# Kernel optimization log

Hardware: AMD Instinct MI355X
Metric: run time of the kernel (lower is better)

The kernel has to match this reference:

```python
"""Hybrid YOCO-style decoder trunk: RWKV-7 time-mixing layers (self-decoder half) followed by
MoBA block-sparse attention layers (cross-decoder half) that all read ONE shared K/V produced
from the residual stream after the last RWKV-7 layer (including its FFN). Every sub-layer is a
pre-RMSNorm, adaLN-modulated (shift/scale/gate from a per-sequence conditioning vector c)
residual branch. Channel mixer: dense SwiGLU. Softmax attention is NoPE with per-head QK RMS-norm.

Inputs:  x (BATCH, SEQ, D_MODEL) float32, c (BATCH, D_MODEL) float32, plus parameters.
Output:  (BATCH, SEQ, D_MODEL).
"""
import jax, jax.numpy as jnp
from jax import lax

D_MODEL = 1024
BATCH = 4
SEQ = 8192
DEPTH = 2

N_A_LAYERS = max(1, DEPTH // 2)
N_B_LAYERS = DEPTH - N_A_LAYERS
HEAD_DIM = 64
N_HEADS_A = D_MODEL // HEAD_DIM
N_HEADS_B = D_MODEL // HEAD_DIM
DECAY_LORA = 64
AAA_LORA = 64
GATE_LORA = 160
N_SHIFT_MIX = 6
FFN_HIDDEN = -(-8 * D_MODEL // (3 * 256)) * 256
MOBA_BLOCK = 256
MOBA_TOPK = 3
Q_CHUNK = 16
NORM_EPS = 1e-6
GN_EPS = 64e-5
L2_EPS = 1e-12


def rms_norm(x, g):
    xf = x.astype(jnp.float32)
    y = xf * lax.rsqrt(jnp.mean(xf * xf, axis=-1, keepdims=True) + NORM_EPS)
    return (y * g.astype(jnp.float32)).astype(x.dtype)


def ada_params(c, w, b, n):
    m = jax.nn.silu(c) @ w + b
    return jnp.split(m[:, None, :], n, axis=-1)


def swiglu(h, w_gate, w_up, w_down):
    return (jax.nn.silu(h @ w_gate) * (h @ w_up)) @ w_down


def _rwkv7_step(S, inp):
    r, w, k, v, a, b = inp
    sa = jnp.einsum('bhij,bhj->bhi', S, a)
    S = S * w[:, :, None, :] + sa[..., None] * b[:, :, None, :] + v[..., None] * k[:, :, None, :]
    y = jnp.einsum('bhij,bhj->bhi', S, r)
    return S, y


def rwkv7_time_mix(h, mu, w_rkv, w0, w1, w2, a0, a1, a2, g1, g2, k_k, k_a, r_k, lnx_g, lnx_b, w_o):
    B, T, D = h.shape
    H, N = N_HEADS_A, HEAD_DIM
    heads = lambda z: z.reshape(B, T, H, N)
    h_prev = jnp.pad(h, ((0, 0), (1, 0), (0, 0)))[:, :-1]
    xs = h[None] + (h_prev - h)[None] * mu[:, None, None, :]
    r, k, v = jnp.einsum('sbtd,sde->sbte', xs[:3], w_rkv)
    xw, xa, xg = xs[3], xs[4], xs[5]
    w = -jax.nn.softplus(-(w0 + jnp.tanh(xw @ w1) @ w2)) - 0.5
    a = jax.nn.sigmoid(a0 + (xa @ a1) @ a2)
    g = jax.nn.sigmoid(xg @ g1) @ g2
    kk = heads(k * k_k).astype(jnp.float32)
    kk = kk / jnp.maximum(jnp.sqrt(jnp.sum(kk * kk, axis=-1, keepdims=True)), L2_EPS)
    k = k * (1 + (a - 1) * k_a)
    decay = jnp.exp(-jnp.exp(w.astype(jnp.float32)))
    tm = lambda z: heads(z).astype(jnp.float32).transpose(1, 0, 2, 3)
    kk_t = kk.transpose(1, 0, 2, 3)
    seqs = (tm(r), tm(decay), tm(k), tm(v), -kk_t, kk_t * tm(a))
    S0 = jnp.zeros((B, H, N, N), jnp.float32)
    _, y = lax.scan(_rwkv7_step, S0, seqs)
    y = y.transpose(1, 0, 2, 3)
    mean = jnp.mean(y, axis=-1, keepdims=True)
    var = jnp.mean(jnp.square(y - mean), axis=-1, keepdims=True)
    yn = ((y - mean) * lax.rsqrt(var + GN_EPS)).reshape(B, T, D)
    yn = (yn * lnx_g.astype(jnp.float32) + lnx_b.astype(jnp.float32)).astype(h.dtype)
    bonus = jnp.sum(heads(r) * heads(k) * r_k, axis=-1, keepdims=True) * heads(v)
    return ((yn + bonus.reshape(B, T, D)) * g) @ w_o


def shared_kv(x, c, kv_norm_g, kv_w_ada, kv_b_ada, kv_w_k, kv_w_v, k_norm_g):
    B, T, D = x.shape
    H, HD = N_HEADS_B, HEAD_DIM
    shift, scale = ada_params(c, kv_w_ada, kv_b_ada, 2)
    h = rms_norm(x, kv_norm_g) * (1 + scale) + shift
    k = rms_norm((h @ kv_w_k).reshape(B, T, H, HD), k_norm_g)
    v = (h @ kv_w_v).reshape(B, T, H, HD)
    nb = -(-T // MOBA_BLOCK)
    pad = nb * MOBA_BLOCK - T
    to_blocks = lambda z: jnp.pad(z, ((0, 0), (0, pad), (0, 0), (0, 0))).reshape(
        B, nb, MOBA_BLOCK, H, HD).transpose(0, 3, 1, 2, 4)
    kb, vb = to_blocks(k), to_blocks(v)
    kmean = jnp.mean(kb.astype(jnp.float32), axis=3).astype(kb.dtype)
    return kb, vb, kmean


def moba_attention(h, w_q, q_norm_g, kb, vb, kmean, w_o):
    B, T, D = h.shape
    H, HD = N_HEADS_B, HEAD_DIM
    nb = kb.shape[2]
    topk = min(MOBA_TOPK, nb)
    nc = T // Q_CHUNK
    sm_scale = HEAD_DIM ** -0.5
    q = rms_norm((h @ w_q).reshape(B, T, H, HD), q_norm_g)
    q_chunks = q.reshape(B, nc, Q_CHUNK, H, HD).transpose(1, 0, 3, 2, 4)
    bi = jnp.arange(B)[:, None, None, None]
    hi = jnp.arange(H)[None, :, None, None]
    slot = jnp.arange(topk)
    blocks = jnp.arange(nb)
    key_off = jnp.arange(MOBA_BLOCK)
    q_off = jnp.arange(Q_CHUNK)

    def chunk(args):
        qc, ci = args
        t0 = ci * Q_CHUNK
        blk = t0 // MOBA_BLOCK
        gate = jnp.einsum('bhqd,bhnd->bhqn', qc, kmean).astype(jnp.float32)
        gate = jnp.where(blocks < blk, gate, -jnp.inf)
        _, idx = lax.top_k(gate, topk)
        k_sel = kb[bi, hi, idx]
        v_sel = vb[bi, hi, idx]
        s_sel = jnp.einsum('bhqd,bhqskd->bhqsk', qc, k_sel).astype(jnp.float32) * sm_scale
        s_sel = jnp.where((slot < blk)[:, None], s_sel, -jnp.inf)
        k_own = lax.dynamic_index_in_dim(kb, blk, axis=2, keepdims=False)
        v_own = lax.dynamic_index_in_dim(vb, blk, axis=2, keepdims=False)
        s_own = jnp.einsum('bhqd,bhkd->bhqk', qc, k_own).astype(jnp.float32) * sm_scale
        causal = (blk * MOBA_BLOCK + key_off)[None, :] <= (t0 + q_off)[:, None]
        s_own = jnp.where(causal, s_own, -jnp.inf)
        s = jnp.concatenate([s_sel.reshape(B, H, Q_CHUNK, topk * MOBA_BLOCK), s_own], axis=-1)
        p = jax.nn.softmax(s, axis=-1).astype(vb.dtype)
        p_sel = p[..., :topk * MOBA_BLOCK].reshape(B, H, Q_CHUNK, topk, MOBA_BLOCK)
        p_own = p[..., topk * MOBA_BLOCK:]
        return (jnp.einsum('bhqsk,bhqskd->bhqd', p_sel, v_sel)
                + jnp.einsum('bhqk,bhkd->bhqd', p_own, v_own))

    o = lax.map(chunk, (q_chunks, jnp.arange(nc)))
    o = o.transpose(1, 0, 3, 2, 4).reshape(B, T, D)
    return o @ w_o


def setup_inputs(seed: int = 0) -> dict:
    key = jax.random.key(seed)
    ks = iter(jax.random.split(key, 40))
    f32 = jnp.float32
    D, F, NA, NBL, HD = D_MODEL, FFN_HIDDEN, N_A_LAYERS, N_B_LAYERS, HEAD_DIM
    nrm = lambda shape, s: jax.random.normal(next(ks), shape, f32) * s
    uni = lambda shape, lo, hi: jax.random.uniform(next(ks), shape, f32, lo, hi)
    return {
        "x": nrm((BATCH, SEQ, D), 1.0),
        "c": nrm((BATCH, D), 1.0),
        "norm_g": 1.0 + nrm((DEPTH, 2, D), 0.1),
        "w_ada": nrm((DEPTH, 2, D, 3 * D), 0.5 * D ** -0.5),
        "b_ada": nrm((DEPTH, 2, 3 * D), 0.02),
        "rw_mu": uni((NA, N_SHIFT_MIX, D), 0.0, 1.0),
        "rw_w_rkv": nrm((NA, 3, D, D), D ** -0.5),
        "rw_w0": uni((NA, D), -6.0, 0.0),
        "rw_w1": nrm((NA, D, DECAY_LORA), D ** -0.5),
        "rw_w2": nrm((NA, DECAY_LORA, D), 0.5 * DECAY_LORA ** -0.5),
        "rw_a0": nrm((NA, D), 0.5),
        "rw_a1": nrm((NA, D, AAA_LORA), D ** -0.5),
        "rw_a2": nrm((NA, AAA_LORA, D), AAA_LORA ** -0.5),
        "rw_g1": nrm((NA, D, GATE_LORA), D ** -0.5),
        "rw_g2": nrm((NA, GATE_LORA, D), GATE_LORA ** -0.5),
        "rw_k_k": 0.85 + nrm((NA, D), 0.1),
        "rw_k_a": 1.0 + nrm((NA, D), 0.1),
        "rw_r_k": nrm((NA, N_HEADS_A, HD), 0.1),
        "rw_lnx_g": 1.0 + nrm((NA, D), 0.1),
        "rw_lnx_b": nrm((NA, D), 0.02),
        "rw_w_o": nrm((NA, D, D), D ** -0.5),
        "ffn_w_gate": nrm((DEPTH, D, F), D ** -0.5),
        "ffn_w_up": nrm((DEPTH, D, F), D ** -0.5),
        "ffn_w_down": nrm((DEPTH, F, D), F ** -0.5),
        "kv_norm_g": 1.0 + nrm((D,), 0.1),
        "kv_w_ada": nrm((D, 2 * D), 0.5 * D ** -0.5),
        "kv_b_ada": nrm((2 * D,), 0.02),
        "kv_w_k": nrm((D, D), D ** -0.5),
        "kv_w_v": nrm((D, D), D ** -0.5),
        "k_norm_g": 1.0 + nrm((HD,), 0.1),
        "mb_w_q": nrm((NBL, D, D), D ** -0.5),
        "mb_q_norm_g": 1.0 + nrm((NBL, HD), 0.1),
        "mb_w_o": nrm((NBL, D, D), D ** -0.5),
    }


def reference(x, c, norm_g, w_ada, b_ada, rw_mu, rw_w_rkv, rw_w0, rw_w1, rw_w2, rw_a0, rw_a1, rw_a2,
              rw_g1, rw_g2, rw_k_k, rw_k_a, rw_r_k, rw_lnx_g, rw_lnx_b, rw_w_o,
              ffn_w_gate, ffn_w_up, ffn_w_down, kv_norm_g, kv_w_ada, kv_b_ada, kv_w_k, kv_w_v,
              k_norm_g, mb_w_q, mb_q_norm_g, mb_w_o):
    kb = vb = kmean = None
    for i in range(DEPTH):
        shift, scale, gate = ada_params(c, w_ada[i, 0], b_ada[i, 0], 3)
        h = rms_norm(x, norm_g[i, 0]) * (1 + scale) + shift
        if i < N_A_LAYERS:
            j = i
            mix = rwkv7_time_mix(h, rw_mu[j], rw_w_rkv[j], rw_w0[j], rw_w1[j], rw_w2[j],
                                 rw_a0[j], rw_a1[j], rw_a2[j], rw_g1[j], rw_g2[j],
                                 rw_k_k[j], rw_k_a[j], rw_r_k[j], rw_lnx_g[j], rw_lnx_b[j], rw_w_o[j])
        else:
            j = i - N_A_LAYERS
            mix = moba_attention(h, mb_w_q[j], mb_q_norm_g[j], kb, vb, kmean, mb_w_o[j])
        x = x + gate * mix
        shift, scale, gate = ada_params(c, w_ada[i, 1], b_ada[i, 1], 3)
        h = rms_norm(x, norm_g[i, 1]) * (1 + scale) + shift
        x = x + gate * swiglu(h, ffn_w_gate[i], ffn_w_up[i], ffn_w_down[i])
        if i == N_A_LAYERS - 1:
            kb, vb, kmean = shared_kv(x, c, kv_norm_g, kv_w_ada, kv_b_ada, kv_w_k, kv_w_v, k_norm_g)
    return x
```

## Files before the change

kernel.hip:

```cpp
#include <hip/hip_runtime.h>
#include <hip/hip_cooperative_groups.h>
#include <cstdio>
namespace cg = cooperative_groups;

typedef unsigned short u16;
typedef __attribute__((ext_vector_type(8))) short bf16x8;
typedef __attribute__((ext_vector_type(4))) float f32x4;

#ifndef SINGLE_LAUNCH
#define SINGLE_LAUNCH 1
#endif

constexpr int NT = 512;
constexpr int NWV = 8;
constexpr int DM = 1024, NB = 4, TT = 8192, MT = NB * TT, FF = 2816, NH = 16;
constexpr int MODLD = 14336;
constexpr size_t MiB = 1u << 20;
constexpr size_t M1 = 1048576;

constexpr size_t WT_RKV = 0;
constexpr size_t WT_W1 = WT_RKV + 3 * M1;
constexpr size_t WT_A1 = WT_W1 + 256 * 1024;
constexpr size_t WT_G1 = WT_A1 + 256 * 1024;
constexpr size_t WT_W2 = WT_G1 + 256 * 1024;
constexpr size_t WT_A2 = WT_W2 + 256 * 1024;
constexpr size_t WT_G2 = WT_A2 + 256 * 1024;
constexpr size_t WT_WO = WT_G2 + 256 * 1024;
constexpr size_t WT_GU = WT_WO + M1;
constexpr size_t WT_DN = WT_GU + 2 * 5632 * 1024;
constexpr size_t WT_KVK = WT_DN + 2 * 1024 * 2816;
constexpr size_t WT_KVV = WT_KVK + M1;
constexpr size_t WT_Q = WT_KVV + M1;
constexpr size_t WT_MBO = WT_Q + M1;
constexpr size_t WT_END = WT_MBO + M1;
static_assert(WT_END * 2 <= 52 * MiB, "wt region");
constexpr size_t OFF_MOD = 52 * MiB;
constexpr size_t OFF_CNT = OFF_MOD + 4 * MODLD * 4;
constexpr size_t OFF_KMEAN = OFF_CNT + 2048 * 4;
constexpr size_t OFF_LSE = 53 * MiB;
constexpr size_t OFF_SLOT0 = 64 * MiB;
#define SLOT(i) (OFF_SLOT0 + (size_t)(i) * 64 * MiB)
#define DSLOT(p, i) ((unsigned char*)(p).out + (size_t)(i) * 64 * MiB)

constexpr int STG_LD = 132;
constexpr int STG_BYTES = 128 * STG_LD * 4;
constexpr int SMEM_BYTES = 2 * STG_BYTES + 256;

struct Params {
  const float* in[33];
  float* out;
  unsigned char* ws;
};

typedef __bf16 bf2v __attribute__((ext_vector_type(2)));
typedef float f2v __attribute__((ext_vector_type(2)));
__device__ __forceinline__ unsigned pack2(float a, float b) {
  f2v f = {a, b};
  bf2v r = __builtin_convertvector(f, bf2v);
  return __builtin_bit_cast(unsigned, r);
}
__device__ __forceinline__ u16 f2bf(float f) { return (u16)(pack2(f, 0.f) & 0xffffu); }
__device__ __forceinline__ float bf2f(u16 h) { return __uint_as_float(((unsigned)h) << 16); }
__device__ __forceinline__ float bflo(unsigned x) { return __uint_as_float(x << 16); }
__device__ __forceinline__ float bfhi(unsigned x) { return __uint_as_float(x & 0xffff0000u); }
__device__ __forceinline__ float frcp_(float x) { return __builtin_amdgcn_rcpf(x); }
__device__ __forceinline__ float sigmoidf_(float x) { return frcp_(1.f + __expf(-x)); }
__device__ __forceinline__ float siluf_(float x) { return x * frcp_(1.f + __expf(-x)); }
__device__ __forceinline__ float tanhf_(float x) { return 1.f - 2.f * frcp_(1.f + __expf(2.f * x)); }

template <int CTRL>
__device__ __forceinline__ float dppf(float x) {
  return __int_as_float(__builtin_amdgcn_update_dpp(0, __float_as_int(x), CTRL, 0xF, 0xF, true));
}
__device__ __forceinline__ float allreduce16(float x) {
  x += dppf<0xB1>(x);
  x += dppf<0x4E>(x);
  x += dppf<0x124>(x);
  x += dppf<0x128>(x);
  return x;
}
__device__ __forceinline__ float wave_sum(float x) {
#pragma unroll
  for (int o = 32; o >= 1; o >>= 1) x += __shfl_xor(x, o);
  return x;
}

__device__ __forceinline__ void unpack8(uint4 u, float* f) {
  f[0] = bflo(u.x); f[1] = bfhi(u.x); f[2] = bflo(u.y); f[3] = bfhi(u.y);
  f[4] = bflo(u.z); f[5] = bfhi(u.z); f[6] = bflo(u.w); f[7] = bfhi(u.w);
}
__device__ __forceinline__ uint4 pack8(const float* f) {
  uint4 o; o.x = pack2(f[0], f[1]); o.y = pack2(f[2], f[3]); o.z = pack2(f[4], f[5]); o.w = pack2(f[6], f[7]); return o;
}

struct TJob { const float* src; u16* dst; int K, N, Kp, Np, mode, which; };

__device__ __forceinline__ TJob get_job(const Params& p, int j) {
  u16* wt = (u16*)p.ws;
  TJob t;
// ... 220 lines not shown
    const float rt = first ? 0.f : rsqrtf(st * (1.f / DM) + 1e-6f);
    const float* mb = mod + (size_t)(row >> 13) * MODLD;
#pragma unroll
    for (int ch = 0; ch < 2; ++ch) {
      const int col = (lane + 64 * ch) * 8;
      float4 sh0 = *(const float4*)(mb + col), sh1 = *(const float4*)(mb + col + 4);
      float4 sc0 = *(const float4*)(mb + 1024 + col), sc1 = *(const float4*)(mb + 1024 + col + 4);
      float4 gm0 = *(const float4*)(g1 + col), gm1 = *(const float4*)(g1 + col + 4);
      const float gmv[8] = {gm0.x, gm0.y, gm0.z, gm0.w, gm1.x, gm1.y, gm1.z, gm1.w};
      const float sh[8] = {sh0.x, sh0.y, sh0.z, sh0.w, sh1.x, sh1.y, sh1.z, sh1.w};
      const float sc[8] = {sc0.x, sc0.y, sc0.z, sc0.w, sc1.x, sc1.y, sc1.z, sc1.w};
      const float xv[8] = {v[2 * ch].x, v[2 * ch].y, v[2 * ch].z, v[2 * ch].w, v[2 * ch + 1].x, v[2 * ch + 1].y, v[2 * ch + 1].z, v[2 * ch + 1].w};
      const float uv[8] = {u[2 * ch].x, u[2 * ch].y, u[2 * ch].z, u[2 * ch].w, u[2 * ch + 1].x, u[2 * ch + 1].y, u[2 * ch + 1].z, u[2 * ch + 1].w};
      float h[8], d[8];
#pragma unroll
      for (int e = 0; e < 8; ++e) {
        const float gg = gmv[e] * (1.f + sc[e]);
        h[e] = xv[e] * rs * gg + sh[e];
        const float q = first ? 0.f : (uv[e] * rt * gg + sh[e]);
        d[e] = q - h[e];
      }
#pragma unroll
      for (int s6 = 0; s6 < 6; ++s6) {
        float o[8];
#pragma unroll
        for (int e = 0; e < 8; ++e) o[e] = h[e] + d[e] * muv[s6][ch][e];
        *(uint4*)((u16*)(p.ws + SLOT(s6)) + (size_t)row * DM + col) = pack8(o);
      }
    }
#pragma unroll
    for (int i = 0; i < 4; ++i) { v[i] = vn[i]; u[i] = un[i]; }
  }
}

enum { EPI_BF16 = 0, EPI_TANH, EPI_SIG, EPI_DECAY, EPI_AK, EPI_RESID, EPI_SWIGLU, EPI_HEADNORM, EPI_VT };
struct Epi {
  u16* o16; float* o32; const float* res; const float* gate; int ldo;
  const float* v0; const float* v1; const float* v2;
  u16* kbuf; u16* kkbuf; u16* abbuf;
};

constexpr int G_BK = 64, G_HALF = 128, G_HT = G_HALF * G_BK;

__device__ __forceinline__ int lds_byte(int r, int c) {
  int st = (r >> 4) * 2 + (c >> 5), rr = r & 15, cc = c & 31, ob = rr * 64 + cc * 2;
  return st * 1024 + (ob ^ (((ob >> 9) & 1) << 5));
}
__device__ __forceinline__ void stage_rc(int b, int& R, int& C) {
  int st = b / 1024, sb = b % 1024, swz = sb ^ (((sb >> 9) & 1) << 5);
  R = (st >> 1) * 16 + swz / 64; C = (st & 1) * 32 + (swz % 64) / 2;
}

#define IS(x) ((((EPISET) >> (x)) & 1) && epi == (x))
template <int EPISET>
__device__ __forceinline__ void gemm_tile(const u16* __restrict__ A, const u16* __restrict__ Bt, const int K,
                                          const int brow, const int bcol, const int epi, const Epi& e, unsigned char* smem) {
  u16* shm = (u16*)smem;
#define SA(b, h) (shm + ((b) * 2 + (h)) * G_HT)
#define SB(b, h) (shm + (4 + (b) * 2 + (h)) * G_HT)
#define STAGE(P, BASE, br, kt) do { const char* _gb = (const char*)((BASE) + (long)(br) * K + (long)(kt) * G_BK); \
      __builtin_amdgcn_global_load_lds((const unsigned*)(_gb + (size_t)voff), \
        (__attribute__((address_space(3))) unsigned*)((char*)(P) + threadIdx.x * 16), 16, 0, 0); \
      __builtin_amdgcn_global_load_lds((const unsigned*)(_gb + (size_t)K * 128 + (size_t)voff), \
        (__attribute__((address_space(3))) unsigned*)((char*)(P) + threadIdx.x * 16 + 8192), 16, 0, 0); } while (0)
#define LDA(dst, b, h) for (int m = 0; m < 4; ++m) for (int k = 0; k < 2; ++k) \
    dst[m][k] = *reinterpret_cast<const bf16x8*>((char*)SA(b, h) + lds_byte(wr * 64 + m * 16 + fr, k * 32 + fq * 8))
#define LDB(dst, b, h) for (int n = 0; n < 2; ++n) for (int k = 0; k < 2; ++k) \
    dst[n][k] = *reinterpret_cast<const bf16x8*>((char*)SB(b, h) + lds_byte(wc * 32 + n * 16 + fr, k * 32 + fq * 8))
#define MMA(ai, bj, At_, Bt_) do { __builtin_amdgcn_s_setprio(1); \
    for (int m = 0; m < 4; ++m) for (int n = 0; n < 2; ++n) for (int k = 0; k < 2; ++k) \
      acc[ai][bj][m][n] = __builtin_amdgcn_mfma_f32_16x16x32_bf16(At_[m][k], Bt_[n][k], acc[ai][bj][m][n], 0, 0, 0); \
    __builtin_amdgcn_s_setprio(0); } while (0)
#define WAIT_V(n) asm volatile("s_waitcnt vmcnt(" #n ")" ::: "memory")
#define WAIT_L(n) asm volatile("s_waitcnt lgkmcnt(" #n ")" ::: "memory")
#define BAR __builtin_amdgcn_s_barrier()
#define SCHED __builtin_amdgcn_sched_barrier(0)
  const int tid = threadIdx.x;
  const int wid = tid >> 6, lane = tid & 63, wr = wid >> 2, wc = wid & 3, fr = lane & 15, fq = lane >> 4;
  f32x4 acc[2][2][4][2] = {};
  bf16x8 At[4][2], B0[2][2], B1[2][2];
  int nt = K / G_BK;
  asm volatile("" : "+s"(nt));
  unsigned voff;
  { int _r, _c; stage_rc(tid * 16, _r, _c); voff = (unsigned)(_r * K + _c) * 2u; }
  __syncthreads();
  STAGE(SB(0, 0), Bt, bcol, 0); STAGE(SA(0, 0), A, brow, 0);
  STAGE(SB(0, 1), Bt, bcol + G_HALF, 0); STAGE(SA(0, 1), A, brow + G_HALF, 0);
  if (wr == 1) BAR;
  WAIT_V(4); BAR;
  STAGE(SB(1, 0), Bt, bcol, 1); STAGE(SA(1, 0), A, brow, 1); STAGE(SB(1, 1), Bt, bcol + G_HALF, 1);
  WAIT_V(6); BAR;
#pragma unroll 1
  for (int t = 0; t < nt - 2; t += 2) {
    LDB(B0, 0, 0); SCHED; LDA(At, 0, 0); STAGE(SA(1, 1), A, brow + G_HALF, t + 1);
    WAIT_L(8); BAR; WAIT_L(0); MMA(0, 0, At, B0); BAR; SCHED;
    LDB(B1, 0, 1); STAGE(SB(0, 0), Bt, bcol, t + 2);
    BAR; WAIT_L(0); MMA(0, 1, At, B1); BAR;
    LDA(At, 0, 1); STAGE(SA(0, 0), A, brow, t + 2);
    BAR; WAIT_L(0); MMA(1, 0, At, B0); BAR; SCHED;
    STAGE(SB(0, 1), Bt, bcol + G_HALF, t + 2);
    WAIT_V(6); BAR; MMA(1, 1, At, B1); BAR;
    LDB(B0, 1, 0); SCHED; LDA(At, 1, 0); STAGE(SA(0, 1), A, brow + G_HALF, t + 2);
    WAIT_L(8); BAR; WAIT_L(0); MMA(0, 0, At, B0); BAR; SCHED;
    LDB(B1, 1, 1); STAGE(SB(1, 0), Bt, bcol, t + 3);
    BAR; WAIT_L(0); MMA(0, 1, At, B1); BAR;
    LDA(At, 1, 1); STAGE(SA(1, 0), A, brow, t + 3);
    BAR; WAIT_L(0); MMA(1, 0, At, B0); BAR; SCHED;
    STAGE(SB(1, 1), Bt, bcol + G_HALF, t + 3);
    WAIT_V(6); BAR; MMA(1, 1, At, B1); BAR;
  }
  { LDB(B0, 0, 0); LDA(At, 0, 0); STAGE(SA(1, 1), A, brow + G_HALF, nt - 1);
    BAR; WAIT_L(0); MMA(0, 0, At, B0); BAR;
    LDB(B1, 0, 1); BAR; WAIT_L(0); MMA(0, 1, At, B1); BAR;
    LDA(At, 0, 1); WAIT_V(4); BAR; WAIT_L(0); MMA(1, 0, At, B0); MMA(1, 1, At, B1); BAR; }
  { LDB(B0, 1, 0); LDA(At, 1, 0); WAIT_V(2); BAR; WAIT_L(0); MMA(0, 0, At, B0); BAR;
    LDB(B1, 1, 1); WAIT_V(0); BAR; WAIT_L(0); MMA(0, 1, At, B1); BAR;
    LDA(At, 1, 1); BAR; WAIT_L(0); MMA(1, 0, At, B0); MMA(1, 1, At, B1); BAR; }
  if (wr == 0) BAR;
#undef SA
#undef SB
#undef STAGE
#undef LDA
#undef LDB
#undef MMA
#undef WAIT_V
#undef WAIT_L
#undef BAR
#undef SCHED

  int tid_e;
  asm volatile("v_mov_b32 %0, %1" : "=v"(tid_e) : "v"(tid));
  const int wid_e = tid_e >> 6, lane_e = tid_e & 63, wr_e = wid_e >> 2, wc_e = wid_e & 3, fr_e = lane_e & 15, fq_e = lane_e >> 4;
#pragma unroll
  for (int ai = 0; ai < 2; ++ai)
#pragma unroll
    for (int bj = 0; bj < 2; ++bj) {
      float* stg = (float*)(smem + ((ai * 2 + bj) & 1) * STG_BYTES);
      if (IS(EPI_VT)) {
#pragma unroll
        for (int m = 0; m < 4; ++m)
#pragma unroll
          for (int n = 0; n < 2; ++n) {
            f32x4 a4 = acc[ai][bj][m][n];
            *(float4*)(stg + (wc_e * 32 + n * 16 + fr_e) * STG_LD + wr_e * 64 + m * 16 + fq_e * 4) = make_float4(a4[0], a4[1], a4[2], a4[3]);
          }
      } else {
#pragma unroll
        for (int m = 0; m < 4; ++m)
#pragma unroll
          for (int n = 0; n < 2; ++n)
#pragma unroll
            for (int j = 0; j < 4; ++j)
              stg[(wr_e * 64 + m * 16 + fq_e * 4 + j) * STG_LD + wc_e * 32 + n * 16 + fr_e] = acc[ai][bj][m][n][j];
      }
      __syncthreads();
      const int r0 = brow + ai * 128, c0 = bcol + bj * 128;
      if (IS(EPI_SWIGLU)) {
#pragma unroll
        for (int i = 0; i < 2; ++i) {
          const int item = tid_e + NT * i;
          const int row = item >> 3, o0 = (item & 7) * 8;
          const int gc = (o0 >> 4) * 32 + (o0 & 15);
          const float* sp = stg + row * STG_LD + gc;
          float4 g0 = *(const float4*)(sp), g1 = *(const float4*)(sp + 4);
          float4 u0 = *(const float4*)(sp + 16), u1 = *(const float4*)(sp + 20);
          float o[8] = {siluf_(g0.x) * u0.x, siluf_(g0.y) * u0.y, siluf_(g0.z) * u0.z, siluf_(g0.w) * u0.w,
                        siluf_(g1.x) * u1.x, siluf_(g1.y) * u1.y, siluf_(g1.z) * u1.z, siluf_(g1.w) * u1.w};
          *(uint4*)(e.o16 + (size_t)(r0 + row) * FF + (c0 >> 1) + o0) = pack8(o);
        }
      } else if (IS(EPI_VT)) {
#pragma unroll 1
        for (int i = 0; i < 4; ++i) {
          const int item = tid_e + NT * i;
          const int kg = item & 15, dl = item >> 4;
          const float* sp = stg + dl * STG_LD + kg * 8;
          float4 a = *(const float4*)sp, b4 = *(const float4*)(sp + 4);
          float o[8] = {a.x, a.y, a.z, a.w, b4.x, b4.y, b4.z, b4.w};
          const int tok = r0 + kg * 8;
          const int b = tok >> 13, t = tok & (TT - 1), nblk = t >> 8, key = t & 255;
          const int col = c0 + dl, h = col >> 6, d = col & 63;
          *(uint4*)(e.o16 + ((size_t)(((b * 16 + h) * 32 + nblk) * 64 + d)) * 256 + key) = pack8(o);
        }
      } else {
#pragma unroll 1
        for (int i = 0; i < 4; ++i) {
          const int row = (tid_e >> 4) + 32 * i, cg = tid_e & 15;
          const float* sp = stg + row * STG_LD + cg * 8;
          float4 a = *(const float4*)sp, b4 = *(const float4*)(sp + 4);
          float v[8] = {a.x, a.y, a.z, a.w, b4.x, b4.y, b4.z, b4.w};
          const int grow = r0 + row, gcol = c0 + cg * 8;
          if (IS(EPI_BF16) || IS(EPI_TANH) || IS(EPI_SIG)) {
#pragma unroll
            for (int q = 0; q < 8; ++q) {
              if (IS(EPI_TANH)) v[q] = tanhf_(v[q]);
              if (IS(EPI_SIG)) v[q] = sigmoidf_(v[q]);
            }
            *(uint4*)(e.o16 + (size_t)grow * e.ldo + gcol) = pack8(v);
          } else if (IS(EPI_DECAY)) {
            float4 w0a = *(const float4*)(e.v0 + gcol), w0b = *(const float4*)(e.v0 + gcol + 4);
            float w0[8] = {w0a.x, w0a.y, w0a.z, w0a.w, w0b.x, w0b.y, w0b.z, w0b.w};
            float o[8];
#pragma unroll
            for (int q = 0; q < 8; ++q) {
              o[q] = __expf(-0.60653066f * sigmoidf_(w0[q] + v[q]));
            }
            float* op = e.o32 + (size_t)grow * DM + gcol;
            *(float4*)op = make_float4(o[0], o[1], o[2], o[3]);
            *(float4*)(op + 4) = make_float4(o[4], o[5], o[6], o[7]);
          } else if (IS(EPI_AK)) {
            const size_t off = (size_t)grow * DM + gcol;
            float kv[8]; unpack8(*(const uint4*)(e.kbuf + off), kv);
            float4 t0 = *(const float4*)(e.v0 + gcol), t1 = *(const float4*)(e.v0 + gcol + 4);
            float a0[8] = {t0.x, t0.y, t0.z, t0.w, t1.x, t1.y, t1.z, t1.w};
            t0 = *(const float4*)(e.v1 + gcol); t1 = *(const float4*)(e.v1 + gcol + 4);
            float kkc[8] = {t0.x, t0.y, t0.z, t0.w, t1.x, t1.y, t1.z, t1.w};
            t0 = *(const float4*)(e.v2 + gcol); t1 = *(const float4*)(e.v2 + gcol + 4);
            float kac[8] = {t0.x, t0.y, t0.z, t0.w, t1.x, t1.y, t1.z, t1.w};
            float kkv[8], ss = 0.f;
#pragma unroll
            for (int q = 0; q < 8; ++q) { kkv[q] = kv[q] * kkc[q]; ss += kkv[q] * kkv[q]; }
            ss += __shfl_xor(ss, 1); ss += __shfl_xor(ss, 2); ss += __shfl_xor(ss, 4);
            const float inv = fminf(__builtin_amdgcn_rsqf(ss), 1e12f);
            float o1[8], o2[8], o3[8];
#pragma unroll
            for (int q = 0; q < 8; ++q) {
              const float aa = sigmoidf_(a0[q] + v[q]);
              const float kkn = kkv[q] * inv;
              o1[q] = kv[q] * (1.f + (aa - 1.f) * kac[q]);
              o2[q] = kkn;
              o3[q] = kkn * aa;
            }
            *(uint4*)(e.kbuf + off) = pack8(o1);
            *(uint4*)(e.kkbuf + off) = pack8(o2);
            *(uint4*)(e.abbuf + off) = pack8(o3);
          } else if (IS(EPI_RESID)) {
            const size_t off = (size_t)grow * DM + gcol;
            const float* gp = e.gate + (size_t)(grow >> 13) * MODLD + gcol;
            float rv[8];
            if (e.res) {
              float4 r0v = *(const float4*)(e.res + off), r1v = *(const float4*)(e.res + off + 4);
              rv[0] = r0v.x; rv[1] = r0v.y; rv[2] = r0v.z; rv[3] = r0v.w; rv[4] = r1v.x; rv[5] = r1v.y; rv[6] = r1v.z; rv[7] = r1v.w;
            } else {
              unpack8(*(const uint4*)(e.kbuf + off), rv);
            }
            float4 g0 = *(const float4*)gp, g1 = *(const float4*)(gp + 4);
            const float gg[8] = {g0.x, g0.y, g0.z, g0.w, g1.x, g1.y, g1.z, g1.w};
            float o[8];
#pragma unroll
            for (int q = 0; q < 8; ++q) o[q] = rv[q] + gg[q] * v[q];
            if (e.o32) {
              *(float4*)(e.o32 + off) = make_float4(o[0], o[1], o[2], o[3]);
              *(float4*)(e.o32 + off + 4) = make_float4(o[4], o[5], o[6], o[7]);
            } else {
              *(uint4*)(e.o16 + off) = pack8(o);
            }
          } else if (IS(EPI_HEADNORM)) {
            float ss = 0.f;
#pragma unroll
            for (int q = 0; q < 8; ++q) ss += v[q] * v[q];
            ss += __shfl_xor(ss, 1); ss += __shfl_xor(ss, 2); ss += __shfl_xor(ss, 4);
            const float rs = rsqrtf(ss * (1.f / 64.f) + 1e-6f);
            float4 t0 = *(const float4*)(e.v0 + (gcol & 63)), t1 = *(const float4*)(e.v0 + (gcol & 63) + 4);
            float gn[8] = {t0.x, t0.y, t0.z, t0.w, t1.x, t1.y, t1.z, t1.w};
#pragma unroll
            for (int q = 0; q < 8; ++q) v[q] = v[q] * rs * gn[q];
            *(uint4*)(e.o16 + (size_t)grow * DM + gcol) = pack8(v);
          }
        }
      }
    }
}

__device__ __forceinline__ int tile_remap(int i) {
  const int G = gridDim.x;
  const int b = i % G, r = i / G;
  const int per = G >> 3;
  return r * G + (b & 7) * per + (b >> 3);
}

typedef float v2f __attribute__((ext_vector_type(2)));
constexpr int SC_TC = 16;
constexpr int SC_BUF = 5 * SC_TC * 64 * 4 + SC_TC * 16 * 4;
struct ScanRegs { uint4 a, b; float4 d; uint2 v; };

__device__ __forceinline__ void phase_scan(const Params& p, unsigned char* smem) {
  if (blockIdx.x >= 256) return;
  const int sb = blockIdx.x, bh = sb & 63, rg = sb >> 6;
  const int b = bh >> 4, h = bh & 15;
  const size_t base = (size_t)b * TT * DM + h * 64;
  const u16* Rb = (const u16*)(p.ws + SLOT(6));
  const u16* Kb = (const u16*)DSLOT(p, 0);
  const u16* Vb = (const u16*)DSLOT(p, 1);
  const u16* KKb = (const u16*)(p.ws + SLOT(3));
  const u16* ABb = (const u16*)(p.ws + SLOT(4));
  const float* DECb = (const float*)(p.ws + SLOT(1));
  u16* Yb = (u16*)(p.ws + SLOT(0));
  if (threadIdx.x >= 256) {
    const int tid = threadIdx.x - 256;
    const int ls = (tid & 127) >> 3, lc8 = tid & 7, pair = tid >> 7;
    const u16* pa = (pair ? KKb : Rb) + base + (size_t)ls * DM + lc8 * 8;
    const u16* pb = (pair ? ABb : Kb) + base + (size_t)ls * DM + lc8 * 8;
    const float* pd = DECb + base + (size_t)(tid >> 4) * DM + (tid & 15) * 4;
    const u16* pv = Vb + base + (size_t)((tid & 63) >> 2) * DM + rg * 16 + (tid & 3) * 4;
    auto gload = [&](ScanRegs& R, int t0) {
      const size_t o = (size_t)t0 * DM;
      R.a = *(const uint4*)(pa + o);
      R.b = *(const uint4*)(pb + o);
      R.d = *(const float4*)(pd + o);
      R.v = *(const uint2*)(pv + o);
    };
    auto lstore = [&](const ScanRegs& R, int buf) {
      float* L = (float*)(smem + buf * SC_BUF);
      float* la = L + (pair ? 2 : 0) * (SC_TC * 64) + ls * 64 + lc8 * 8;
      float* lb = L + (pair ? 3 : 1) * (SC_TC * 64) + ls * 64 + lc8 * 8;
      const float sg = pair ? -1.f : 1.f;
      *(float4*)(la) = make_float4(sg * bflo(R.a.x), sg * bfhi(R.a.x), sg * bflo(R.a.y), sg * bfhi(R.a.y));
      *(float4*)(la + 4) = make_float4(sg * bflo(R.a.z), sg * bfhi(R.a.z), sg * bflo(R.a.w), sg * bfhi(R.a.w));
      *(float4*)(lb) = make_float4(bflo(R.b.x), bfhi(R.b.x), bflo(R.b.y), bfhi(R.b.y));
      *(float4*)(lb + 4) = make_float4(bflo(R.b.z), bfhi(R.b.z), bflo(R.b.w), bfhi(R.b.w));
      *(float4*)(L + 4 * (SC_TC * 64) + (tid >> 4) * 64 + (tid & 15) * 4) = R.d;
      if (tid < 64) *(float4*)(L + 5 * (SC_TC * 64) + (tid >> 2) * 16 + (tid & 3) * 4) = make_float4(bflo(R.v.x), bfhi(R.v.x), bflo(R.v.y), bfhi(R.v.y));
    };
    ScanRegs X, Y;
    gload(X, 0);
// ... 406 lines not shown
      const size_t m = (size_t)d.b * TT + t;
      const bf16x8 q0 = *(const bf16x8*)(Qs + swz(row, g));
      const bf16x8 q1 = *(const bf16x8*)(Qs + swz(row, g + 4));
      float mx, l; f32x4 O[4];
      attn_tile<OWN>(q0, q1, d.seg * 128 + row, smem, mx, l, O);
      if (!OWN) {
        if (valid) {
          const float inv = frcp_(l);
          u16* po = part_ptr(p, slot) + m * DM + d.h * 64;
#pragma unroll
          for (int dt = 0; dt < 4; ++dt) {
            uint2 o;
            o.x = pack2(O[dt][0] * inv, O[dt][1] * inv);
            o.y = pack2(O[dt][2] * inv, O[dt][3] * inv);
            *(uint2*)(po + dt * 16 + 4 * g) = o;
          }
          if (g == 0) lse[(size_t)slot * MT * 16 + m * 16 + d.h] = mx + __logf(l);
        }
      } else {
        float ls[3], M2 = mx;
#pragma unroll
        for (int s = 0; s < 3; ++s) { ls[s] = lse[(size_t)s * MT * 16 + m * 16 + d.h]; M2 = fmaxf(M2, ls[s]); }
        const float wo = __expf(mx - M2);
        float ws[3], den = l * wo;
#pragma unroll
        for (int s = 0; s < 3; ++s) { ws[s] = (ls[s] > -1e29f) ? __expf(ls[s] - M2) : 0.f; den += ws[s]; }
        const float inv = frcp_(den);
#pragma unroll
        for (int dt = 0; dt < 4; ++dt) {
          float o0 = O[dt][0] * wo, o1 = O[dt][1] * wo, o2 = O[dt][2] * wo, o3 = O[dt][3] * wo;
#pragma unroll
          for (int s = 0; s < 3; ++s) {
            if (ws[s] != 0.f) {
              const u16* pp = part_ptr(p, s) + m * DM + d.h * 64 + dt * 16 + 4 * g;
              uint2 u = *(const uint2*)pp;
              o0 += ws[s] * bflo(u.x); o1 += ws[s] * bfhi(u.x); o2 += ws[s] * bflo(u.y); o3 += ws[s] * bfhi(u.y);
            }
          }
          uint2 o;
          o.x = pack2(o0 * inv, o1 * inv);
          o.y = pack2(o2 * inv, o3 * inv);
          *(uint2*)(Q + m * DM + d.h * 64 + dt * 16 + 4 * g) = o;
        }
      }
    }
    it += 1;
    if (it >= J) break;
  }
}

#define TILE_LOOP(total) for (int _i = blockIdx.x, _G = gridDim.x, _tot = (total), _end = ((_tot + _G - 1) / _G) * _G; _i < _end; _i += _G)

#define EB(x) (1 << (x))
__device__ __forceinline__ void phase_rkv(const Params& p, unsigned char* smem) {
  const u16* wt = (const u16*)p.ws;
  TILE_LOOP(1536) {
    const int tile = tile_remap(_i);
    if (tile >= 1536) continue;
    const int s = tile >> 9, rem = tile & 511, mt = rem >> 2, nt = rem & 3;
    Epi e{};
    e.o16 = (s == 0) ? (u16*)(p.ws + SLOT(6)) : (u16*)DSLOT(p, s - 1); e.ldo = DM;
    gemm_tile<EB(EPI_BF16)>((const u16*)(p.ws + SLOT(s)), wt + WT_RKV + (size_t)s * M1, DM, mt * 256, nt * 256, EPI_BF16, e, smem);
  }
}

__device__ __forceinline__ void phase_lora1(const Params& p, unsigned char* smem) {
  const u16* wt = (const u16*)p.ws;
  u16* lora = (u16*)(p.ws + SLOT(0));
  TILE_LOOP(384) {
    const int tile = _i;
    if (tile >= 384) continue;
    const int j = tile >> 7, mt = tile & 127;
    Epi e{};
    e.o16 = lora + (size_t)j * MT * 256; e.ldo = 256;
    const u16* A = (const u16*)(p.ws + SLOT(3 + j));
    const u16* B = wt + WT_W1 + (size_t)j * 256 * 1024;
    const int epi = (j == 0) ? EPI_TANH : (j == 1) ? EPI_BF16 : EPI_SIG;
    gemm_tile<EB(EPI_TANH) | EB(EPI_BF16) | EB(EPI_SIG)>(A, B, DM, mt * 256, 0, epi, e, smem);
  }
}

__device__ __forceinline__ void phase_lora2(const Params& p, unsigned char* smem) {
  const u16* wt = (const u16*)p.ws;
  const u16* lora = (const u16*)(p.ws + SLOT(0));
  TILE_LOOP(1536) {
    const int tile = tile_remap(_i);
    if (tile >= 1536) continue;
    const int which = tile >> 9, rem = tile & 511, mt = rem >> 2, nt = rem & 3;
    Epi e{};
    e.o32 = (float*)(p.ws + SLOT(1));
    e.v0 = (which == 0) ? p.in[7] : p.in[10]; e.v1 = p.in[15]; e.v2 = p.in[16];
    e.kbuf = (u16*)DSLOT(p, 0); e.kkbuf = (u16*)(p.ws + SLOT(3)); e.abbuf = (u16*)(p.ws + SLOT(4));
    e.o16 = (u16*)(p.ws + SLOT(5)); e.ldo = DM;
    const int epi = (which == 0) ? EPI_DECAY : (which == 1) ? EPI_AK : EPI_BF16;
    gemm_tile<EB(EPI_DECAY) | EB(EPI_AK) | EB(EPI_BF16)>(lora + (size_t)which * MT * 256, wt + WT_W2 + (size_t)which * 256 * 1024, 256,
                                                        mt * 256, nt * 256, epi, e, smem);
  }
}

__device__ __forceinline__ void phase_resid(const Params& p, const u16* A, int K, const u16* Bt, const float* res32, const u16* res16,
                                            float* out32, u16* out16, int gate_off, unsigned char* smem) {
  const float* mod = (const float*)(p.ws + OFF_MOD);
  TILE_LOOP(512) {
    const int tile = tile_remap(_i);
    if (tile >= 512) continue;
    const int mt = tile >> 2, nt = tile & 3;
    Epi e{};
    e.o32 = out32; e.o16 = out16; e.res = res32; e.kbuf = (u16*)res16; e.gate = mod + gate_off;
    gemm_tile<EB(EPI_RESID)>(A, Bt, K, mt * 256, nt * 256, EPI_RESID, e, smem);
  }
}

__device__ __forceinline__ void phase_ffn_up(const Params& p, const u16* A, const u16* Bt, u16* act, unsigned char* smem) {
  TILE_LOOP(128 * 22) {
    const int tile = tile_remap(_i);
    if (tile >= 128 * 22) continue;
    const int st = tile >> 5, w = tile & 31;
    int mt2, nt2;
    if (st < 80) { mt2 = (st / 5) * 8 + (w >> 2); nt2 = (st % 5) * 4 + (w & 3); }
    else { mt2 = (st - 80) * 16 + (w >> 1); nt2 = 20 + (w & 1); }
    Epi e{};
    e.o16 = act;
    gemm_tile<EB(EPI_SWIGLU)>(A, Bt, DM, mt2 * 256, nt2 * 256, EPI_SWIGLU, e, smem);
  }
}

__device__ __forceinline__ void phase_qkv(const Params& p, unsigned char* smem) {
  const u16* wt = (const u16*)p.ws;
  TILE_LOOP(1536) {
    const int tile = tile_remap(_i);
    if (tile >= 1536) continue;
    const int which = tile >> 9, rem = tile & 511, mt = rem >> 2, nt = rem & 3;
    Epi e{};
    e.o16 = (u16*)(p.ws + (which == 0 ? SLOT(1) : which == 1 ? SLOT(2) : SLOT(4)));
    e.v0 = (which == 0) ? p.in[29] : p.in[31];
    const u16* A = (const u16*)(p.ws + (which == 2 ? SLOT(3) : SLOT(0)));
    const u16* B = wt + WT_KVK + (size_t)which * M1;
    const int epi = (which == 1) ? EPI_VT : EPI_HEADNORM;
    gemm_tile<EB(EPI_HEADNORM) | EB(EPI_VT)>(A, B, DM, mt * 256, nt * 256, epi, e, smem);
  }
}

constexpr int NPHASES = 21;
#ifdef ONLY_PHASE
#define PEN(k) ((k) == ONLY_PHASE)
#else
#define PEN(k) true
#endif
#define RUN(k, call) if (ph0 <= (k) && (k) < ph1) { if (PEN(k)) { call; } if ((k) + 1 < ph1) grid.sync(); }

__global__ void __launch_bounds__(512, 2) mega(Params p, int ph0, int ph1) {
  __shared__ __attribute__((aligned(16))) unsigned char smem[SMEM_BYTES];
  cg::grid_group grid = cg::this_grid();
  const float* mod = (const float*)(p.ws + OFF_MOD);
  const u16* wt = (const u16*)p.ws;
  RUN(0, phase_prep(p, smem))
  RUN(1, phase_norm_xs(p))
  RUN(2, phase_rkv(p, smem))
  RUN(3, phase_lora1(p, smem))
  RUN(4, phase_lora2(p, smem))
  RUN(5, phase_scan(p, smem))
  RUN(6, phase_gn(p))
  RUN(7, phase_resid(p, (const u16*)(p.ws + SLOT(0)), DM, wt + WT_WO, p.in[0], nullptr, nullptr, (u16*)(p.ws + SLOT(1)), 2048, smem))
  RUN(8, phase_norm((const u16*)(p.ws + SLOT(1)), p.in[2] + 1024, mod, 3072, 3072 + 1024, (u16*)(p.ws + SLOT(3)), nullptr, 0, 0, nullptr))
  RUN(9, phase_ffn_up(p, (const u16*)(p.ws + SLOT(3)), wt + WT_GU, (u16*)(p.ws + SLOT(4)), smem))
  RUN(10, phase_resid(p, (const u16*)(p.ws + SLOT(4)), FF, wt + WT_DN, nullptr, (const u16*)(p.ws + SLOT(1)), nullptr, (u16*)DSLOT(p, 0), 3072 + 2048, smem))
  RUN(11, phase_norm((const u16*)DSLOT(p, 0), p.in[24], mod, 12288, 12288 + 1024, (u16*)(p.ws + SLOT(0)), p.in[2] + 2048, 6144, 6144 + 1024, (u16*)(p.ws + SLOT(3))))
  RUN(12, phase_qkv(p, smem))
  RUN(13, phase_kmean(p))
  RUN(14, phase_gate(p))
  RUN(15, phase_attn<false>(p, smem))
  RUN(16, phase_attn<true>(p, smem))
  RUN(17, phase_resid(p, (const u16*)(p.ws + SLOT(4)), DM, wt + WT_MBO, nullptr, (const u16*)DSLOT(p, 0), nullptr, (u16*)(p.ws + SLOT(5)), 6144 + 2048, smem))
  RUN(18, phase_norm((const u16*)(p.ws + SLOT(5)), p.in[2] + 3072, mod, 9216, 9216 + 1024, (u16*)(p.ws + SLOT(0)), nullptr, 0, 0, nullptr))
  RUN(19, phase_ffn_up(p, (const u16*)(p.ws + SLOT(0)), wt + WT_GU + (size_t)5632 * 1024, (u16*)(p.ws + SLOT(1)), smem))
  RUN(20, phase_resid(p, (const u16*)(p.ws + SLOT(1)), FF, wt + WT_DN + (size_t)1024 * 2816, nullptr, (const u16*)(p.ws + SLOT(5)), p.out, nullptr, 9216 + 2048, smem))
}

extern "C" void kernel_launch(void* const* d_in, const int* in_sizes, int n_in, void* d_out, int out_size,
                              void* d_ws, size_t ws_size, hipStream_t stream) {
  static int grid_blocks = 0;
  if (!grid_blocks) {
    int dev = 0, cus = 0, per_cu = 0;
    (void)hipGetDevice(&dev);
    (void)hipDeviceGetAttribute(&cus, hipDeviceAttributeMultiprocessorCount, dev);
    (void)hipOccupancyMaxActiveBlocksPerMultiprocessor(&per_cu, mega, NT, 0);
    if (per_cu < 1) per_cu = 1;
    grid_blocks = cus;
    if (grid_blocks > cus * per_cu) grid_blocks = cus * per_cu;
    grid_blocks &= ~7;
  }
  Params p{};
  for (int i = 0; i < 33; ++i) p.in[i] = (const float*)d_in[i];
// ... 12 lines not shown
```

Measured before the change: 4.104 ms.

## Prefetch next GEMM tile's first K-stage during the current tile's epilogue

```diff
diff --git a/kernel.hip b/kernel.hip
--- a/kernel.hip
+++ b/kernel.hip
@@ -44,7 +44,7 @@
 
 constexpr int STG_LD = 132;
 constexpr int STG_BYTES = 128 * STG_LD * 4;
-constexpr int SMEM_BYTES = 2 * STG_BYTES + 256;
+constexpr int SMEM_BYTES = 163840;
 
 struct Params {
   const float* in[33];
@@ -371,9 +371,11 @@
 }
 
 #define IS(x) ((((EPISET) >> (x)) & 1) && epi == (x))
-template <int EPISET>
+template <int EPISET, bool PF = false>
 __device__ __forceinline__ void gemm_tile(const u16* __restrict__ A, const u16* __restrict__ Bt, const int K,
-                                          const int brow, const int bcol, const int epi, const Epi& e, unsigned char* smem) {
+                                          const int brow, const int bcol, const int epi, const Epi& e, unsigned char* smem,
+                                          const bool pf_first = true, const bool pf_next = false,
+                                          const u16* nA = nullptr, const u16* nBt = nullptr, const int nbrow = 0, const int nbcol = 0) {
   u16* shm = (u16*)smem;
 #define SA(b, h) (shm + ((b) * 2 + (h)) * G_HT)
 #define SB(b, h) (shm + (4 + (b) * 2 + (h)) * G_HT)
@@ -402,9 +404,13 @@
   asm volatile("" : "+s"(nt));
   unsigned voff;
   { int _r, _c; stage_rc(tid * 16, _r, _c); voff = (unsigned)(_r * K + _c) * 2u; }
-  __syncthreads();
-  STAGE(SB(0, 0), Bt, bcol, 0); STAGE(SA(0, 0), A, brow, 0);
-  STAGE(SB(0, 1), Bt, bcol + G_HALF, 0); STAGE(SA(0, 1), A, brow + G_HALF, 0);
+  if (!PF || pf_first) {
+    __syncthreads();
+    STAGE(SB(0, 0), Bt, bcol, 0); STAGE(SA(0, 0), A, brow, 0);
+    STAGE(SB(0, 1), Bt, bcol + G_HALF, 0); STAGE(SA(0, 1), A, brow + G_HALF, 0);
+  } else {
+    WAIT_L(0); BAR;
+  }
   if (wr == 1) BAR;
   WAIT_V(4); BAR;
   STAGE(SB(1, 0), Bt, bcol, 1); STAGE(SA(1, 0), A, brow, 1); STAGE(SB(1, 1), Bt, bcol + G_HALF, 1);
@@ -436,16 +442,6 @@
     LDB(B1, 1, 1); WAIT_V(0); BAR; WAIT_L(0); MMA(0, 1, At, B1); BAR;
     LDA(At, 1, 1); BAR; WAIT_L(0); MMA(1, 0, At, B0); MMA(1, 1, At, B1); BAR; }
   if (wr == 0) BAR;
-#undef SA
-#undef SB
-#undef STAGE
-#undef LDA
-#undef LDB
-#undef MMA
-#undef WAIT_V
-#undef WAIT_L
-#undef BAR
-#undef SCHED
 
   int tid_e;
   asm volatile("v_mov_b32 %0, %1" : "=v"(tid_e) : "v"(tid));
@@ -454,14 +450,16 @@
   for (int ai = 0; ai < 2; ++ai)
 #pragma unroll
     for (int bj = 0; bj < 2; ++bj) {
-      float* stg = (float*)(smem + ((ai * 2 + bj) & 1) * STG_BYTES);
+      const bool lastq = PF && (ai * 2 + bj) == 3;
+      float* stg = lastq ? (float*)(smem + 98304) : (float*)(smem + ((ai * 2 + bj) & 1) * STG_BYTES);
+      const int LD = lastq ? 128 : STG_LD;
       if (IS(EPI_VT)) {
 #pragma unroll
         for (int m = 0; m < 4; ++m)
 #pragma unroll
           for (int n = 0; n < 2; ++n) {
             f32x4 a4 = acc[ai][bj][m][n];
-            *(float4*)(stg + (wc_e * 32 + n * 16 + fr_e) * STG_LD + wr_e * 64 + m * 16 + fq_e * 4) = make_float4(a4[0], a4[1], a4[2], a4[3]);
+            *(float4*)(stg + (wc_e * 32 + n * 16 + fr_e) * LD + wr_e * 64 + m * 16 + fq_e * 4) = make_float4(a4[0], a4[1], a4[2], a4[3]);
           }
       } else {
 #pragma unroll
@@ -470,9 +468,13 @@
           for (int n = 0; n < 2; ++n)
 #pragma unroll
             for (int j = 0; j < 4; ++j)
-              stg[(wr_e * 64 + m * 16 + fq_e * 4 + j) * STG_LD + wc_e * 32 + n * 16 + fr_e] = acc[ai][bj][m][n][j];
+              stg[(wr_e * 64 + m * 16 + fq_e * 4 + j) * LD + wc_e * 32 + n * 16 + fr_e] = acc[ai][bj][m][n][j];
       }
       __syncthreads();
+      if (lastq && pf_next) {
+        STAGE(SB(0, 0), nBt, nbcol, 0); STAGE(SA(0, 0), nA, nbrow, 0);
+        STAGE(SB(0, 1), nBt, nbcol + G_HALF, 0); STAGE(SA(0, 1), nA, nbrow + G_HALF, 0);
+      }
       const int r0 = brow + ai * 128, c0 = bcol + bj * 128;
       if (IS(EPI_SWIGLU)) {
 #pragma unroll
@@ -480,7 +482,7 @@
           const int item = tid_e + NT * i;
           const int row = item >> 3, o0 = (item & 7) * 8;
           const int gc = (o0 >> 4) * 32 + (o0 & 15);
-          const float* sp = stg + row * STG_LD + gc;
+          const float* sp = stg + row * LD + gc;
           float4 g0 = *(const float4*)(sp), g1 = *(const float4*)(sp + 4);
           float4 u0 = *(const float4*)(sp + 16), u1 = *(const float4*)(sp + 20);
           float o[8] = {siluf_(g0.x) * u0.x, siluf_(g0.y) * u0.y, siluf_(g0.z) * u0.z, siluf_(g0.w) * u0.w,
@@ -492,7 +494,7 @@
         for (int i = 0; i < 4; ++i) {
           const int item = tid_e + NT * i;
           const int kg = item & 15, dl = item >> 4;
-          const float* sp = stg + dl * STG_LD + kg * 8;
+          const float* sp = stg + dl * LD + kg * 8;
           float4 a = *(const float4*)sp, b4 = *(const float4*)(sp + 4);
           float o[8] = {a.x, a.y, a.z, a.w, b4.x, b4.y, b4.z, b4.w};
           const int tok = r0 + kg * 8;
@@ -504,7 +506,7 @@
 #pragma unroll 1
         for (int i = 0; i < 4; ++i) {
           const int row = (tid_e >> 4) + 32 * i, cg = tid_e & 15;
-          const float* sp = stg + row * STG_LD + cg * 8;
+          const float* sp = stg + row * LD + cg * 8;
           float4 a = *(const float4*)sp, b4 = *(const float4*)(sp + 4);
           float v[8] = {a.x, a.y, a.z, a.w, b4.x, b4.y, b4.z, b4.w};
           const int grow = r0 + row, gcol = c0 + cg * 8;
@@ -589,6 +591,17 @@
       }
     }
 }
+
+#undef SA
+#undef SB
+#undef STAGE
+#undef LDA
+#undef LDB
+#undef MMA
+#undef WAIT_V
+#undef WAIT_L
+#undef BAR
+#undef SCHED
 
 __device__ __forceinline__ int tile_remap(int i) {
   const int G = gridDim.x;
@@ -1101,32 +1114,51 @@
 #define TILE_LOOP(total) for (int _i = blockIdx.x, _G = gridDim.x, _tot = (total), _end = ((_tot + _G - 1) / _G) * _G; _i < _end; _i += _G)
 
 #define EB(x) (1 << (x))
+struct TileD { const u16* A; const u16* B; int brow, bcol, epi; u16* o16; int ldo; const float* v0; };
+
+__device__ __forceinline__ TileD rkv_tile(const Params& p, int i) {
+  const u16* wt = (const u16*)p.ws;
+  const int tile = tile_remap(i);
+  const int s = tile >> 9, rem = tile & 511, mt = rem >> 2, nt = rem & 3;
+  TileD t;
+  t.A = (const u16*)(p.ws + SLOT(s)); t.B = wt + WT_RKV + (size_t)s * M1; t.brow = mt * 256; t.bcol = nt * 256; t.epi = EPI_BF16;
+  t.o16 = (s == 0) ? (u16*)(p.ws + SLOT(6)) : (u16*)DSLOT(p, s - 1); t.ldo = DM; t.v0 = nullptr;
+  return t;
+}
 __device__ __forceinline__ void phase_rkv(const Params& p, unsigned char* smem) {
+  const int G = gridDim.x, total = 1536;
+  for (int i = blockIdx.x; i < total; i += G) {
+    const TileD t = rkv_tile(p, i);
+    const bool has_next = (i + G) < total;
+    const TileD n = rkv_tile(p, has_next ? i + G : i);
+    Epi e{};
+    e.o16 = t.o16; e.ldo = t.ldo;
+    gemm_tile<EB(EPI_BF16), true>(t.A, t.B, DM, t.brow, t.bcol, EPI_BF16, e, smem, i == (int)blockIdx.x, has_next, n.A, n.B, n.brow, n.bcol);
+  }
+  __syncthreads();
+}
+
+__device__ __forceinline__ TileD lora1_tile(const Params& p, int tile) {
   const u16* wt = (const u16*)p.ws;
-  TILE_LOOP(1536) {
-    const int tile = tile_remap(_i);
-    if (tile >= 1536) continue;
-    const int s = tile >> 9, rem = tile & 511, mt = rem >> 2, nt = rem & 3;
+  const int j = tile >> 7, mt = tile & 127;
+  TileD t;
+  t.A = (const u16*)(p.ws + SLOT(3 + j)); t.B = wt + WT_W1 + (size_t)j * 256 * 1024; t.brow = mt * 256; t.bcol = 0;
+  t.epi = (j == 0) ? EPI_TANH : (j == 1) ? EPI_BF16 : EPI_SIG;
+  t.o16 = (u16*)(p.ws + SLOT(0)) + (size_t)j * MT * 256; t.ldo = 256; t.v0 = nullptr;
+  return t;
+}
+__device__ __forceinline__ void phase_lora1(const Params& p, unsigned char* smem) {
+  const int G = gridDim.x, total = 384;
+  for (int i = blockIdx.x; i < total; i += G) {
+    const TileD t = lora1_tile(p, i);
+    const bool has_next = (i + G) < total;
+    const TileD n = lora1_tile(p, has_next ? i + G : i);
     Epi e{};
-    e.o16 = (s == 0) ? (u16*)(p.ws + SLOT(6)) : (u16*)DSLOT(p, s - 1); e.ldo = DM;
-    gemm_tile<EB(EPI_BF16)>((const u16*)(p.ws + SLOT(s)), wt + WT_RKV + (size_t)s * M1, DM, mt * 256, nt * 256, EPI_BF16, e, smem);
-  }
-}
-
-__device__ __forceinline__ void phase_lora1(const Params& p, unsigned char* smem) {
-  const u16* wt = (const u16*)p.ws;
-  u16* lora = (u16*)(p.ws + SLOT(0));
-  TILE_LOOP(384) {
-    const int tile = _i;
-    if (tile >= 384) continue;
-    const int j = tile >> 7, mt = tile & 127;
-    Epi e{};
-    e.o16 = lora + (size_t)j * MT * 256; e.ldo = 256;
-    const u16* A = (const u16*)(p.ws + SLOT(3 + j));
-    const u16* B = wt + WT_W1 + (size_t)j * 256 * 1024;
-    const int epi = (j == 0) ? EPI_TANH : (j == 1) ? EPI_BF16 : EPI_SIG;
-    gemm_tile<EB(EPI_TANH) | EB(EPI_BF16) | EB(EPI_SIG)>(A, B, DM, mt * 256, 0, epi, e, smem);
-  }
+    e.o16 = t.o16; e.ldo = t.ldo;
+    gemm_tile<EB(EPI_TANH) | EB(EPI_BF16) | EB(EPI_SIG), true>(t.A, t.B, DM, t.brow, t.bcol, t.epi, e, smem,
+                                                              i == (int)blockIdx.x, has_next, n.A, n.B, n.brow, n.bcol);
+  }
+  __syncthreads();
 }
 
 __device__ __forceinline__ void phase_lora2(const Params& p, unsigned char* smem) {
@@ -1160,34 +1192,50 @@
   }
 }
 
+__device__ __forceinline__ void ffn_up_coords(int i, int& mt2, int& nt2) {
+  const int tile = tile_remap(i);
+  const int st = tile >> 5, w = tile & 31;
+  if (st < 80) { mt2 = (st / 5) * 8 + (w >> 2); nt2 = (st % 5) * 4 + (w & 3); }
+  else { mt2 = (st - 80) * 16 + (w >> 1); nt2 = 20 + (w & 1); }
+}
 __device__ __forceinline__ void phase_ffn_up(const Params& p, const u16* A, const u16* Bt, u16* act, unsigned char* smem) {
-  TILE_LOOP(128 * 22) {
-    const int tile = tile_remap(_i);
-    if (tile >= 128 * 22) continue;
-    const int st = tile >> 5, w = tile & 31;
-    int mt2, nt2;
-    if (st < 80) { mt2 = (st / 5) * 8 + (w >> 2); nt2 = (st % 5) * 4 + (w & 3); }
-    else { mt2 = (st - 80) * 16 + (w >> 1); nt2 = 20 + (w & 1); }
+  const int G = gridDim.x, total = 128 * 22;
+  for (int i = blockIdx.x; i < total; i += G) {
+    int mt2, nt2, mtn = 0, ntn = 0;
+    ffn_up_coords(i, mt2, nt2);
+    const bool has_next = (i + G) < total;
+    if (has_next) ffn_up_coords(i + G, mtn, ntn);
     Epi e{};
     e.o16 = act;
-    gemm_tile<EB(EPI_SWIGLU)>(A, Bt, DM, mt2 * 256, nt2 * 256, EPI_SWIGLU, e, smem);
-  }
-}
-
+    gemm_tile<EB(EPI_SWIGLU), true>(A, Bt, DM, mt2 * 256, nt2 * 256, EPI_SWIGLU, e, smem,
+                                    i == (int)blockIdx.x, has_next, A, Bt, mtn * 256, ntn * 256);
+  }
+  __syncthreads();
+}
+
+__device__ __forceinline__ TileD qkv_tile(const Params& p, int i) {
+  const u16* wt = (const u16*)p.ws;
+  const int tile = tile_remap(i);
+  const int which = tile >> 9, rem = tile & 511, mt = rem >> 2, nt = rem & 3;
+  TileD t;
+  t.A = (const u16*)(p.ws + (which == 2 ? SLOT(3) : SLOT(0))); t.B = wt + WT_KVK + (size_t)which * M1;
+  t.brow = mt * 256; t.bcol = nt * 256; t.epi = (which == 1) ? EPI_VT : EPI_HEADNORM;
+  t.o16 = (u16*)(p.ws + (which == 0 ? SLOT(1) : which == 1 ? SLOT(2) : SLOT(4))); t.ldo = DM;
+  t.v0 = (which == 0) ? p.in[29] : p.in[31];
+  return t;
+}
 __device__ __forceinline__ void phase_qkv(const Params& p, unsigned char* smem) {
-  const u16* wt = (const u16*)p.ws;
-  TILE_LOOP(1536) {
-    const int tile = tile_remap(_i);
-    if (tile >= 1536) continue;
-    const int which = tile >> 9, rem = tile & 511, mt = rem >> 2, nt = rem & 3;
+  const int G = gridDim.x, total = 1536;
+  for (int i = blockIdx.x; i < total; i += G) {
+    const TileD t = qkv_tile(p, i);
+    const bool has_next = (i + G) < total;
+    const TileD n = qkv_tile(p, has_next ? i + G : i);
     Epi e{};
-    e.o16 = (u16*)(p.ws + (which == 0 ? SLOT(1) : which == 1 ? SLOT(2) : SLOT(4)));
-    e.v0 = (which == 0) ? p.in[29] : p.in[31];
-    const u16* A = (const u16*)(p.ws + (which == 2 ? SLOT(3) : SLOT(0)));
-    const u16* B = wt + WT_KVK + (size_t)which * M1;
-    const int epi = (which == 1) ? EPI_VT : EPI_HEADNORM;
-    gemm_tile<EB(EPI_HEADNORM) | EB(EPI_VT)>(A, B, DM, mt * 256, nt * 256, epi, e, smem);
-  }
+    e.o16 = t.o16; e.v0 = t.v0;
+    gemm_tile<EB(EPI_HEADNORM) | EB(EPI_VT), true>(t.A, t.B, DM, t.brow, t.bcol, t.epi, e, smem,
+                                                   i == (int)blockIdx.x, has_next, n.A, n.B, n.brow, n.bcol);
+  }
+  __syncthreads();
 }
 
 constexpr int NPHASES = 21;
```

After: 4.080 ms, median of 2. Within noise of the previous version (-0.6%).
